# Performance work log

Hardware: AMD Instinct MI355X
Metric: run time of the kernel (lower is better)

## Reference

```python
import math
import jax, jax.numpy as jnp
from jax import lax


D_MODEL = 2048
BATCH = 8
SEQ = 4096
DEPTH = 1

SSM_WIDTH = D_MODEL // 2
SSM_GROUP = 16
SSM_N_GROUPS = SSM_WIDTH // SSM_GROUP
SSM_STATE = 64
ATTN_HEAD_DIM = 64
ATTN_Q_HEADS = (D_MODEL - SSM_WIDTH) // ATTN_HEAD_DIM
ATTN_KV_HEADS = 4
ATTN_REP = ATTN_Q_HEADS // ATTN_KV_HEADS
ATTN_Q_WIDTH = ATTN_Q_HEADS * ATTN_HEAD_DIM
ATTN_KV_WIDTH = ATTN_KV_HEADS * ATTN_HEAD_DIM
WINDOW = 128
MIX_WIDTH = SSM_WIDTH + ATTN_Q_WIDTH
IN_PROJ_WIDTH = SSM_WIDTH + ATTN_Q_WIDTH + 2 * ATTN_KV_WIDTH
REL_BUCKETS = 32
REL_MAX_DIST = 128
MEM_LEN = 256
MEM_HEADS = 4
MEM_HEAD_DIM = 128
MEM_WIDTH = MEM_HEADS * MEM_HEAD_DIM
PEER_HEADS = 8
PEER_N_KEYS = 128
PEER_N_EXPERTS = PEER_N_KEYS * PEER_N_KEYS
PEER_TOPK = 16
PEER_KEY_DIM = 256
PEER_HALF = PEER_KEY_DIM // 2
PEER_TOKEN_BLOCK = 128
NORM_EPS = 1e-6
DT_MIN = 1e-3
DT_MAX = 1e-1


F32 = jnp.float32


def rmsnorm(x, g):
    x32 = x.astype(F32)
    y = x32 * lax.rsqrt(jnp.mean(x32 * x32, axis=-1, keepdims=True) + NORM_EPS)
    return (y * g.astype(F32)).astype(x.dtype)


def s5_mixer(u, lam_re, lam_im, b_re, b_im, c_re, c_im, d, log_dt, w_glu, b_glu):
    bsz, L, _ = u.shape
    lam = lax.complex(lam_re.astype(F32), lam_im.astype(F32))
    dt = jnp.exp(log_dt.astype(F32))[:, None]
    lam_bar = jnp.exp(lam * dt)
    b = lax.complex(b_re.astype(F32), b_im.astype(F32))
    b_bar = ((lam_bar - 1.0) / lam)[..., None] * b
    c = lax.complex(c_re.astype(F32), c_im.astype(F32))
    ug = u.astype(F32).reshape(bsz, L, SSM_N_GROUPS, SSM_GROUP)

    def combine(left, right):
        a_l, s_l = left
        a_r, s_r = right
        return a_r * a_l, a_r * s_l + s_r

    def scan_one(u_seq):
        bu = jnp.einsum('gph,lgh->lgp', b_bar, u_seq.astype(jnp.complex64))
        a = jnp.broadcast_to(lam_bar, bu.shape)
        _, states = lax.associative_scan(combine, (a, bu), axis=0)
        return jnp.einsum('ghp,lgp->lgh', c, states).real

    y = lax.map(scan_one, ug) + d.astype(F32)[None, None] * ug
    y = jax.nn.gelu(y.reshape(bsz, L, SSM_WIDTH))
    return y * jax.nn.sigmoid(y @ w_glu.astype(F32) + b_glu.astype(F32))


def t5_bucket(dist):
    max_exact = REL_BUCKETS // 2
    d_f = jnp.maximum(dist, 1).astype(F32)
    large = max_exact + (jnp.log(d_f / max_exact) / math.log(REL_MAX_DIST / max_exact)
                         * (REL_BUCKETS - max_exact)).astype(jnp.int32)
    large = jnp.minimum(large, REL_BUCKETS - 1)
    return jnp.where(dist < max_exact, dist, large)


def sliding_window_gqa_sinks(q, k, v, sinks, rel_bias):
    bsz, L = q.shape[0], q.shape[1]
    nb = L // WINDOW
    qb = q.reshape(bsz, nb, WINDOW, ATTN_KV_HEADS, ATTN_REP, ATTN_HEAD_DIM)

    def windows(t):
        tp = jnp.pad(t, ((0, 0), (WINDOW, 0), (0, 0), (0, 0)))
        tp = tp.reshape(bsz, nb + 1, WINDOW, ATTN_KV_HEADS, ATTN_HEAD_DIM)
        return jnp.concatenate([tp[:, :-1], tp[:, 1:]], axis=2)

    kw = windows(k)
    vw = windows(v)
    scores = jnp.einsum('bnqgrd,bnkgd->bngrqk', qb, kw).astype(F32) * (ATTN_HEAD_DIM ** -0.5)
    qi = jnp.arange(WINDOW)[:, None]
    kj = jnp.arange(2 * WINDOW)[None, :]
    dist = qi + WINDOW - kj
    in_window = (dist >= 0) & (dist < WINDOW)
    key_pos = jnp.arange(nb)[:, None, None] * WINDOW + kj[None] - WINDOW
    valid = in_window[None] & (key_pos >= 0)
    bias = rel_bias.astype(F32)[t5_bucket(jnp.clip(dist, 0, WINDOW - 1))]
    bias = bias.transpose(2, 0, 1).reshape(ATTN_KV_HEADS, ATTN_REP, WINDOW, 2 * WINDOW)
    scores = jnp.where(valid[None, :, None, None], scores + bias[None, None], -jnp.inf)
    sink = jnp.broadcast_to(
        sinks.astype(F32).reshape(ATTN_KV_HEADS, ATTN_REP)[None, None, :, :, None, None],
        scores.shape[:-1] + (1,))
    p = jax.nn.softmax(jnp.concatenate([scores, sink], axis=-1), axis=-1)[..., :-1]
    out = jnp.einsum('bngrqk,bnkgd->bnqgrd', p.astype(vw.dtype), vw)
    return out.reshape(bsz, L, ATTN_Q_WIDTH)


def memory_cross_attention(hn, mem_n, w_cq, w_ckv, w_co):
    bsz, L, _ = hn.shape
    q = (hn @ w_cq).reshape(bsz, L, MEM_HEADS, MEM_HEAD_DIM)
    kv = (mem_n @ w_ckv).reshape(bsz, mem_n.shape[1], 2, MEM_HEADS, MEM_HEAD_DIM)
    k = kv[:, :, 0]
    v = kv[:, :, 1]
    s = jnp.einsum('blhd,bmhd->bhlm', q, k).astype(F32) * (MEM_HEAD_DIM ** -0.5)
    p = jax.nn.softmax(s, axis=-1)
    o = jnp.einsum('bhlm,bmhd->blhd', p.astype(v.dtype), v).reshape(bsz, L, MEM_WIDTH)
    return o @ w_co


def peer_ffn(hn, w_q, sub_keys, u_tab, v_tab):
    bsz, L, D = hn.shape
    tokens = hn.reshape(-1, PEER_TOKEN_BLOCK, D)

    def block(xb):
        T = xb.shape[0]
        q = (xb @ w_q).reshape(T, PEER_HEADS, 2, PEER_HALF)
        s = jnp.einsum('thcd,hckd->thck', q, sub_keys).astype(F32)
        s_top, i_top = lax.top_k(s, PEER_TOPK)
        cand = s_top[:, :, 0, :, None] + s_top[:, :, 1, None, :]
        cand_idx = i_top[:, :, 0, :, None] * PEER_N_KEYS + i_top[:, :, 1, None, :]
        best, pos = lax.top_k(cand.reshape(T, PEER_HEADS, PEER_TOPK * PEER_TOPK), PEER_TOPK)
        idx = jnp.take_along_axis(cand_idx.reshape(T, PEER_HEADS, PEER_TOPK * PEER_TOPK), pos, axis=-1)
        g = jax.nn.softmax(best, axis=-1)
        act = jax.nn.gelu(jnp.einsum('td,thkd->thk', xb, u_tab[idx]).astype(F32))
        coef = (g * act).astype(xb.dtype)
        return jnp.einsum('thk,thkd->td', coef, v_tab[idx])

    return lax.map(block, tokens).reshape(bsz, L, D)


def setup_inputs(seed: int = 0) -> dict:
    key = jax.random.key(seed)
    ks = jax.random.split(key, 32)
    nrm = lambda k, shape, s: jax.random.normal(k, shape, F32) * s
    G, P, H = SSM_N_GROUPS, SSM_STATE, SSM_GROUP
    x = jax.random.normal(ks[0], (BATCH, SEQ, D_MODEL), F32)
    mem = jax.random.normal(ks[1], (BATCH, MEM_LEN, D_MODEL), F32)
    rel_bias = nrm(ks[2], (REL_BUCKETS, ATTN_Q_HEADS), 0.5)
    norm_mix = 1.0 + nrm(ks[3], (DEPTH, D_MODEL), 0.02)
    w_in = nrm(ks[4], (DEPTH, D_MODEL, IN_PROJ_WIDTH), D_MODEL ** -0.5)
    n_idx = jnp.arange(P, dtype=F32)
    ssm_lambda_re = -0.5 + nrm(ks[5], (DEPTH, G, P), 0.01)
    ssm_lambda_im = math.pi * n_idx[None, None] + nrm(ks[6], (DEPTH, G, P), 0.01)
    ssm_b_re = nrm(ks[7], (DEPTH, G, P, H), (2 * H) ** -0.5)
    ssm_b_im = nrm(ks[8], (DEPTH, G, P, H), (2 * H) ** -0.5)
    ssm_c_re = nrm(ks[9], (DEPTH, G, H, P), (2 * P) ** -0.5)
    ssm_c_im = nrm(ks[10], (DEPTH, G, H, P), (2 * P) ** -0.5)
    ssm_d = nrm(ks[11], (DEPTH, G, H), 1.0)
    ssm_log_dt = jax.random.uniform(ks[12], (DEPTH, G), F32, math.log(DT_MIN), math.log(DT_MAX))
    ssm_w_glu = nrm(ks[13], (DEPTH, SSM_WIDTH, SSM_WIDTH), SSM_WIDTH ** -0.5)
    ssm_b_glu = nrm(ks[14], (DEPTH, SSM_WIDTH), 0.01)
    attn_sinks = nrm(ks[15], (DEPTH, ATTN_Q_HEADS), 1.0)
    w_out = nrm(ks[16], (DEPTH, MIX_WIDTH, D_MODEL), MIX_WIDTH ** -0.5)
    norm_cross = 1.0 + nrm(ks[17], (DEPTH, D_MODEL), 0.02)
    norm_mem = 1.0 + nrm(ks[18], (DEPTH, D_MODEL), 0.02)
    w_cq = nrm(ks[19], (DEPTH, D_MODEL, MEM_WIDTH), D_MODEL ** -0.5)
    w_ckv = nrm(ks[20], (DEPTH, D_MODEL, 2 * MEM_WIDTH), D_MODEL ** -0.5)
    w_co = nrm(ks[21], (DEPTH, MEM_WIDTH, D_MODEL), MEM_WIDTH ** -0.5)
    norm_ffn = 1.0 + nrm(ks[22], (DEPTH, D_MODEL), 0.02)
    peer_w_q = nrm(ks[23], (DEPTH, D_MODEL, PEER_HEADS * PEER_KEY_DIM), D_MODEL ** -0.5)
    peer_sub_keys = nrm(ks[24], (DEPTH, PEER_HEADS, 2, PEER_N_KEYS, PEER_HALF), PEER_HALF ** -0.5)
    peer_u = nrm(ks[25], (DEPTH, PEER_N_EXPERTS, D_MODEL), D_MODEL ** -0.5)
    peer_v = nrm(ks[26], (DEPTH, PEER_N_EXPERTS, D_MODEL), 0.1)
    norm_final = 1.0 + nrm(ks[27], (D_MODEL,), 0.02)
    return {'x': x, 'mem': mem, 'rel_bias': rel_bias, 'norm_mix': norm_mix, 'w_in': w_in,
            'ssm_lambda_re': ssm_lambda_re, 'ssm_lambda_im': ssm_lambda_im,
            'ssm_b_re': ssm_b_re, 'ssm_b_im': ssm_b_im, 'ssm_c_re': ssm_c_re, 'ssm_c_im': ssm_c_im,
            'ssm_d': ssm_d, 'ssm_log_dt': ssm_log_dt, 'ssm_w_glu': ssm_w_glu, 'ssm_b_glu': ssm_b_glu,
            'attn_sinks': attn_sinks, 'w_out': w_out, 'norm_cross': norm_cross, 'norm_mem': norm_mem,
            'w_cq': w_cq, 'w_ckv': w_ckv, 'w_co': w_co, 'norm_ffn': norm_ffn,
            'peer_w_q': peer_w_q, 'peer_sub_keys': peer_sub_keys, 'peer_u': peer_u, 'peer_v': peer_v,
            'norm_final': norm_final}


def reference(x, mem, rel_bias, norm_mix, w_in, ssm_lambda_re, ssm_lambda_im, ssm_b_re, ssm_b_im,
              ssm_c_re, ssm_c_im, ssm_d, ssm_log_dt, ssm_w_glu, ssm_b_glu, attn_sinks, w_out,
              norm_cross, norm_mem, w_cq, w_ckv, w_co, norm_ffn, peer_w_q, peer_sub_keys,
              peer_u, peer_v, norm_final):
    bsz, L, _ = x.shape
    h = x
    for l in range(DEPTH):
        proj = rmsnorm(h, norm_mix[l]) @ w_in[l]
        u_ssm = proj[..., :SSM_WIDTH]
        o = SSM_WIDTH
        q = proj[..., o:o + ATTN_Q_WIDTH].reshape(bsz, L, ATTN_Q_HEADS, ATTN_HEAD_DIM)
        o += ATTN_Q_WIDTH
        k = proj[..., o:o + ATTN_KV_WIDTH].reshape(bsz, L, ATTN_KV_HEADS, ATTN_HEAD_DIM)
        o += ATTN_KV_WIDTH
        v = proj[..., o:o + ATTN_KV_WIDTH].reshape(bsz, L, ATTN_KV_HEADS, ATTN_HEAD_DIM)
        y_ssm = s5_mixer(u_ssm, ssm_lambda_re[l], ssm_lambda_im[l], ssm_b_re[l], ssm_b_im[l],
                         ssm_c_re[l], ssm_c_im[l], ssm_d[l], ssm_log_dt[l], ssm_w_glu[l], ssm_b_glu[l])
        y_attn = sliding_window_gqa_sinks(q, k, v, attn_sinks[l], rel_bias)
        y_mix = jnp.concatenate([y_ssm.astype(h.dtype), y_attn.astype(h.dtype)], axis=-1)
        h = h + y_mix @ w_out[l]
        h = h + memory_cross_attention(rmsnorm(h, norm_cross[l]), rmsnorm(mem, norm_mem[l]),
                                       w_cq[l], w_ckv[l], w_co[l])
        h = h + peer_ffn(rmsnorm(h, norm_ffn[l]), peer_w_q[l], peer_sub_keys[l], peer_u[l], peer_v[l])
    return rmsnorm(h, norm_final)
```

## Files before the change

### kernel.hip

```cpp
#include <hip/hip_runtime.h>
#include <cstdio>
#include <cstdint>
#ifndef ONE_LAUNCH
#define ONE_LAUNCH 1
#endif
#define SN_HD __host__ __device__ __forceinline__
#ifndef SN_HD
#define SN_HD __host__ __device__ __forceinline__
#endif
typedef unsigned int u32;
SN_HD u32 sn_max(u32 a, u32 b) { return a > b ? a : b; }
SN_HD u32 sn_min(u32 a, u32 b) { return a < b ? a : b; }
SN_HD u32 f2key(float f) { u32 u = __builtin_bit_cast(u32, f); return (u & 0x80000000u) ? ~u : (u | 0x80000000u); }
SN_HD float key2f(u32 k) { u32 u = (k & 0x80000000u) ? (k & 0x7fffffffu) : ~k; return __builtin_bit_cast(float, u); }
template <int BASE> SN_HD void bitonic_merge16_desc(u32 (&v)[64]) {
#pragma unroll
    for (int j = 8; j > 0; j >>= 1) {
#pragma unroll
        for (int i = 0; i < 16; ++i) { const int l = i ^ j; if (l > i) { const u32 a = v[BASE + i], b = v[BASE + l]; v[BASE + i] = sn_max(a, b); v[BASE + l] = sn_min(a, b); } }
    }
}
template <int BASE> SN_HD void bitonic_sort16_desc(u32 (&v)[64]) {
#pragma unroll
    for (int k = 2; k <= 16; k <<= 1) {
// ... 492 lines not shown
                const int m = e >> 8, kk = e & 255, p = m & 63, ri = m >> 6, sg = kk >> 4, hp = kk & 15;
                const float ar = pwr[((15 - sg) * 64 + p) * 2], ai = pwr[((15 - sg) * 64 + p) * 2 + 1], xr = bbar[(p * 16 + hp) * 2], xi = bbar[(p * 16 + hp) * 2 + 1];
                Win[e] = (bf16)f2bf(ri ? (ar * xi + ai * xr) : (ar * xr - ai * xi));
            }
            for (int e = qt * 8192 + tid; e < (qt + 1) * 8192; e += NTHREADS) {
                const int mm = e >> 7, m = e & 127, tau = mm >> 4, h = mm & 15, p = m & 63, ri = m >> 6;
                const float ar = pwr[((tau + 1) * 64 + p) * 2], ai = pwr[((tau + 1) * 64 + p) * 2 + 1], cr = cc[(h * 64 + p) * 2], ci = cc[(h * 64 + p) * 2 + 1];
                Wout[e] = (bf16)f2bf(ri ? -(cr * ai + ci * ar) : (cr * ar - ci * ai));
            }
            for (int e = qt * 1024 + tid; e < (qt + 1) * 1024; e += NTHREADS) {
                const int j = e >> 8, h = (e >> 4) & 15, hp = e & 15; float s = 0.f;
                for (int p = 0; p < 64; ++p) { const float ar = pwr[(j * 64 + p) * 2], ai = pwr[(j * 64 + p) * 2 + 1], cr = cc[(h * 64 + p) * 2], ci = cc[(h * 64 + p) * 2 + 1];
                    const float wr = cr * ar - ci * ai, wi = cr * ai + ci * ar; s += wr * bbar[(p * 16 + hp) * 2] - wi * bbar[(p * 16 + hp) * 2 + 1]; }
                if (j == 0 && h == hp) s += dd[g * 16 + h];
                Kt[e] = (bf16)f2bf(s);
            }
            if (tid < 64 && qt == 0) { float* lamq = (float*)(ws + WS_S5_LAM) + g * 128; lamq[2 * tid] = pwr[(16 * 64 + tid) * 2]; lamq[2 * tid + 1] = pwr[(16 * 64 + tid) * 2 + 1]; }
        }
        __syncthreads();
    }
    {
        const float* rel_bias = P.in[2]; float* bt = (float*)(ws + WS_BIAS_TAB);
        for (int e = blockIdx.x * NTHREADS + tid; e < 2048; e += G * NTHREADS) {
            const int hq = e >> 7, dist = e & 127; int bucket = dist;
            if (dist >= 16) { int lg = 16 + (int)(logf((float)dist / 16.0f) / logf(8.0f) * 16.0f); bucket = lg < 31 ? lg : 31; }
            bt[e] = rel_bias[bucket * 16 + hq];
        }
    }
    {
        LAS float* scr = (LAS float*)(lds + wave * 16384);
        const int gw = blockIdx.x * NWAVES + wave, NGW = G * NWAVES;
        constexpr int I0 = 32 * 80, I1 = 16 * 32, I2 = 32 * 64, I3 = 32 * 16, I4 = 32 * 32, I5 = 8 * 64;
        for (int it = gw; it < I0 + I1 + I2 + I3 + I4 + I5; it += NGW) {
            int r = it;
            if (r < I0) { p0_transpose_item(P.in[4], 2048, 2560, (bf16*)(ws + WS_W_IN_T), scr, r, lane); continue; } r -= I0;
            if (r < I1) { p0_transpose_item(P.in[13], 1024, 1024, (bf16*)(ws + WS_W_GLU_T), scr, r, lane); continue; } r -= I1;
            if (r < I2) { p0_transpose_item(P.in[16], 2048, 2048, (bf16*)(ws + WS_W_OUT_T), scr, r, lane); continue; } r -= I2;
            if (r < I3) { p0_transpose_item(P.in[19], 2048, 512, (bf16*)(ws + WS_W_CQ_T), scr, r, lane, P.in[17]); continue; } r -= I3;
            if (r < I4) { p0_transpose_item(P.in[20], 2048, 1024, (bf16*)(ws + WS_W_CKV_T), scr, r, lane); continue; } r -= I4;
            p0_transpose_item(P.in[21], 512, 2048, (bf16*)(ws + WS_W_CO_T), scr, r, lane);
        }
        {
            f32x4 a[8], b[8];
#pragma unroll
            for (int j = 0; j < 8; ++j) { a[j] = ((const f32x4*)(P.in[0] + (size_t)gw * DM))[lane + 64 * j]; b[j] = ((const f32x4*)(P.in[0] + (size_t)(gw + NGW) * DM))[lane + 64 * j]; }
#pragma unroll 1
            for (int m = gw; m < NTOK; m += 2 * NGW) {
                const int mn = (m + 2 * NGW < NTOK) ? m + 2 * NGW : m;
                f32x4 na[8], nb[8];
#pragma unroll
                for (int j = 0; j < 8; ++j) { na[j] = ((const f32x4*)(P.in[0] + (size_t)mn * DM))[lane + 64 * j]; nb[j] = ((const f32x4*)(P.in[0] + (size_t)(mn + NGW) * DM))[lane + 64 * j]; }
                float s0 = 0.f, s1 = 0.f;
#pragma unroll
                for (int j = 0; j < 8; ++j) { s0 += (a[j].x * a[j].x + a[j].y * a[j].y) + (a[j].z * a[j].z + a[j].w * a[j].w); s1 += (b[j].x * b[j].x + b[j].y * b[j].y) + (b[j].z * b[j].z + b[j].w * b[j].w); }
                const float r0 = rsqrtf(wave_sum(s0) * (1.f / DM) + NORM_EPS), r1 = rsqrtf(wave_sum(s1) * (1.f / DM) + NORM_EPS);
                u32x2* o0 = (u32x2*)((bf16*)(ws + WS_HN) + (size_t)m * DM) + lane; u32x2* o1 = (u32x2*)((bf16*)(ws + WS_HN) + (size_t)(m + NGW) * DM) + lane;
#pragma unroll
                for (int j = 0; j < 8; ++j) { const f32x4 g = ((const f32x4*)P.in[3])[lane + 64 * j];
                    u32x2 w0, w1; w0.x = pk2(a[j].x * r0 * g.x, a[j].y * r0 * g.y); w0.y = pk2(a[j].z * r0 * g.z, a[j].w * r0 * g.w); w1.x = pk2(b[j].x * r1 * g.x, b[j].y * r1 * g.y); w1.y = pk2(b[j].z * r1 * g.z, b[j].w * r1 * g.w);
                    o0[64 * j] = w0; o1[64 * j] = w1; }
#pragma unroll
                for (int j = 0; j < 8; ++j) { a[j] = na[j]; b[j] = nb[j]; }
            }
        }
        for (int m = gw; m < 2048; m += NGW) rms_row_to_bf16(P.in[1] + (size_t)m * DM, P.in[18], (bf16*)(ws + WS_MEM_N) + (size_t)m * DM, lane);
    }
}

__device__ __forceinline__ void peer_quant_rows(const Ptrs& P, LAS unsigned char* lds, int wave, int lane, int first, int step, int r_hi) {
    unsigned char* ws = P.ws; (void)lds; (void)wave;
    if (first >= r_hi) return;
    typedef float v16f_t __attribute__((ext_vector_type(16)));
    const int lo4 = 128 * (lane >> 4) + (lane & 15);
#define PQ_SRC(r) (((r) >> 14) ? P.in[26] : P.in[25]) + (size_t)((r) & 16383) * DM
#define PQ_LOAD(V, r) { const f32x4* s4_ = (const f32x4*)(PQ_SRC(r)) + lo4; _Pragma("unroll") for (int q = 0; q < 8; ++q) V[q] = s4_[16 * q]; }
#define PQ_ROW(V, r) { const int t_ = (r) >> 14, e_ = (r) & 16383; float mx = 0.f; \
        if (t_ == 0) { _Pragma("unroll") for (int q = 0; q < 8; ++q) V[q] = V[q] * ((const f32x4*)P.in[22])[lo4 + 16 * q]; } \
        _Pragma("unroll") for (int q = 0; q < 8; ++q) mx = fmaxf(mx, fmaxf(fmaxf(fabsf(V[q].x), fabsf(V[q].y)), fmaxf(fabsf(V[q].z), fabsf(V[q].w)))); \
        _Pragma("unroll") for (int o = 1; o < 64; o <<= 1) mx = fmaxf(mx, __shfl_xor(mx, o)); \
        const float sc = mx > 0.f ? mx * (1.0f / 7.5f) : 1.0f, inv = 1.0f / sc; \
        v16f_t lo16, hi16; \
        _Pragma("unroll") for (int q = 0; q < 8; ++q) { lo16[2 * q] = V[q].x * inv; hi16[2 * q] = V[q].y * inv; lo16[2 * q + 1] = V[q].z * inv; hi16[2 * q + 1] = V[q].w * inv; } \
        const v6u_t wq = __builtin_amdgcn_cvt_scalef32_2xpk16_fp6_f32(lo16, hi16, 1.0f);        \
        unsigned char* dst = ws + (t_ ? WS_PEER_V : WS_PEER_U) + (size_t)(lane >> 4) * PEER_SLICE_BYTES + (size_t)e_ * PEER_SROW + (lane & 15) * 24; \
        *(u32x2*)(dst) = (u32x2){wq[0], wq[1]}; *(u32x2*)(dst + 8) = (u32x2){wq[2], wq[3]}; *(u32x2*)(dst + 16) = (u32x2){wq[4], wq[5]}; \
        if (lane == 0) ((float*)(ws + WS_PEER_SU))[2 * e_ + t_] = sc;        }
    f32x4 va[8], vb[8];
    { const int r1 = first + step < r_hi ? first + step : first; PQ_LOAD(va, first) PQ_LOAD(vb, r1) }
#pragma unroll 1
    for (int rr = first; rr < r_hi; rr += 2 * step) {
        const bool two = rr + step < r_hi;
        const int n0 = rr + 2 * step < r_hi ? rr + 2 * step : rr, n1 = rr + 3 * step < r_hi ? rr + 3 * step : n0;
        f32x4 na[8], nb[8];
        PQ_LOAD(na, n0) PQ_LOAD(nb, n1)
        PQ_ROW(va, rr)
        if (two) PQ_ROW(vb, rr + step)
#pragma unroll
        for (int q = 0; q < 8; ++q) { va[q] = na[q]; vb[q] = nb[q]; }
    }
#undef PQ_SRC
#undef PQ_LOAD
#undef PQ_ROW
}

__device__ __forceinline__ void phase_norm(const float* h, const float* gain, bf16* hn, int G) {
    const int lane = threadIdx.x & 63, wave = __builtin_amdgcn_readfirstlane(threadIdx.x >> 6);
    for (int m = blockIdx.x * NWAVES + wave; m < NTOK; m += G * NWAVES) rms_row_to_bf16(h + (size_t)m * DM, gain, hn + (size_t)m * DM, lane);
}

__device__ __forceinline__ void phase_s5(const Ptrs& P, LAS unsigned char* lds, int G) {
    const int tid = threadIdx.x, l = tid & 63, w = __builtin_amdgcn_readfirstlane(tid >> 6);
    unsigned char* ws = P.ws;
    const bf16* U = (const bf16*)(ws + WS_U); bf16* Y = (bf16*)(ws + WS_YPRE);
    LAS unsigned char* U_l = lds;
    LAS float* S_l = (LAS float*)(lds + 33792);
    LAS bf16* Xs_l = (LAS bf16*)(lds + 33792 + 33280);
    LAS float* Eseg = (LAS float*)(lds + 33792 + 33280 + 17408);
    LAS float* Gcar = (LAS float*)(lds + 33792 + 33280 + 17408 + 4096);
    const int l15 = l & 15, l4 = l >> 4;
    const int uoff = l15 * 528 + (l >> 5) * 32 + (l4 & 1) * 16;
    for (int it = blockIdx.x; it < 512; it += G) {
        const int b = it >> 6, g = it & 63;
        const bf16* Win = (const bf16*)(ws + WS_S5_WIN) + (size_t)g * 32768; const bf16* Wout = (const bf16*)(ws + WS_S5_WOUT) + (size_t)g * 32768; const bf16* Kt = (const bf16*)(ws + WS_S5_K) + (size_t)g * 4096;
        const float* lamq = (const float*)(ws + WS_S5_LAM) + g * 128;
        const bf16* Ug = U + (size_t)(b * 64 + g) * 65536;
        const int p = tid & 63, seg = tid >> 6;
        const float lqr = lamq[2 * p], lqi = lamq[2 * p + 1];
        float l8r = lqr, l8i = lqi;
#pragma unroll
        for (int i = 0; i < 3; ++i) { const float t = l8r * l8r - l8i * l8i; l8i = 2.f * l8r * l8i; l8r = t; }
        __syncthreads();
        if (tid < 64) { Gcar[2 * tid] = 0.f; Gcar[2 * tid + 1] = 0.f; }
#pragma unroll 1
        for (int ps = 0; ps < 4; ++ps) {
#pragma unroll
            for (int i = 0; i < 4; ++i) { const int e = tid + 512 * i, t = e >> 1;
                *(LAS u32x4*)(U_l + (t >> 4) * 528 + (t & 15) * 32 + (e & 1) * 16) = *(const u32x4*)(Ug + (size_t)ps * 16384 + e * 8); }
            bf16x8 Aw[8];
#pragma unroll
            for (int ks = 0; ks < 8; ++ks) Aw[ks] = *(const bf16x8*)(Win + (16 * w + l15) * 256 + 32 * ks + 8 * l4);
            __syncthreads();
#pragma unroll
            for (int cb = 0; cb < 4; ++cb) {
                f32x4 acc = (f32x4){0.f, 0.f, 0.f, 0.f};
#pragma unroll
                for (int ks = 0; ks < 8; ++ks) { const bf16x8 Bf = *(const LAS bf16x8*)(U_l + cb * 8448 + uoff + 64 * ks); acc = MFMA16(Aw[ks], Bf, acc); }
#pragma unroll
                for (int r = 0; r < 4; ++r) S_l[(16 * w + 4 * l4 + r) * 65 + cb * 16 + l15] = acc[r];
            }
            __syncthreads();
            {
                float er = 0.f, ei = 0.f; const int c0 = seg * 8;
#pragma unroll
                for (int i = 0; i < 8; ++i) { const int c = c0 + i; const float sr = S_l[p * 65 + c], si = S_l[(64 + p) * 65 + c];
                    const float t = lqr * er - lqi * ei + sr; ei = lqr * ei + lqi * er + si; er = t; S_l[p * 65 + c] = er; S_l[(64 + p) * 65 + c] = ei; }
                Eseg[(seg * 64 + p) * 2] = er; Eseg[(seg * 64 + p) * 2 + 1] = ei;
                __syncthreads();
                float gr = Gcar[((ps & 1) * 64 + p) * 2], gi = Gcar[((ps & 1) * 64 + p) * 2 + 1];
                for (int s = 0; s < seg; ++s) { const float t = l8r * gr - l8i * gi + Eseg[(s * 64 + p) * 2]; gi = l8r * gi + l8i * gr + Eseg[(s * 64 + p) * 2 + 1]; gr = t; }
                if (seg == 7) { Gcar[(((ps + 1) & 1) * 64 + p) * 2] = l8r * gr - l8i * gi + er; Gcar[(((ps + 1) & 1) * 64 + p) * 2 + 1] = l8r * gi + l8i * gr + ei; }
                float pr = 1.f, pi = 0.f;
#pragma unroll
                for (int i = 0; i < 8; ++i) { const int c = c0 + i;
                    float xr = pr * gr - pi * gi, xi = pr * gi + pi * gr;
                    if (i > 0) { xr += S_l[p * 65 + c - 1]; xi += S_l[(64 + p) * 65 + c - 1]; }
                    Xs_l[c * 136 + p] = (bf16)f2bf(xr); Xs_l[c * 136 + 64 + p] = (bf16)f2bf(xi);
                    const float t = pr * lqr - pi * lqi; pi = pr * lqi + pi * lqr; pr = t; }
            }
// ... 275 lines not shown
    __builtin_amdgcn_sched_barrier(0);
    peer_axpy6(B.v0, c0, acc); __builtin_amdgcn_sched_barrier(0);
    peer_axpy6(B.v1, c1, acc); __builtin_amdgcn_sched_barrier(0);
}
#define XB_TMO      128
#define XB_XCNT(j)  (256  + 64 * (j))
#define XB_XSUB(j)  (1280 + 64 * (j))
#define XB_XGEN(j)  (2304 + 64 * (j))
#define XB_TOP      3328
#define XB_TOPGEN   3392
#define XCD_BAR_WORDS 3456
#define XB_SPIN_CAP (1u << 20)
__device__ __forceinline__ unsigned xb_ld(unsigned* p)              { return __hip_atomic_load(p, __ATOMIC_RELAXED, __HIP_MEMORY_SCOPE_AGENT); }
__device__ __forceinline__ unsigned xb_add(unsigned* p, unsigned v) { return __hip_atomic_fetch_add(p, v, __ATOMIC_RELAXED, __HIP_MEMORY_SCOPE_AGENT); }
__device__ __forceinline__ unsigned xb_xcc_id() { return (unsigned)__builtin_amdgcn_s_getreg((3 << 11) | 20) & 0xFu; }
#define XB_SPIN(cond, bar) do { unsigned _sp = 0; while (cond) { __builtin_amdgcn_s_sleep(1); \
    if ((++_sp & 255u) == 0u) { if (xb_ld(&(bar)[XB_TMO])) break; if (_sp > XB_SPIN_CAP) { atomicAdd(&(bar)[XB_TMO], 1u); break; } } } } while (0)
struct XcdBarrier { unsigned* bar; unsigned x; volatile LAS unsigned* st; };
__device__ __forceinline__ XcdBarrier xcd_barrier_post(unsigned* bar, volatile LAS unsigned* st) {
    XcdBarrier b; b.bar = bar; b.x = xb_xcc_id(); b.st = st;
    if (threadIdx.x == 0) (void)xb_add(&bar[XB_XCNT(b.x)], 1u);
    return b;
}
__device__ __forceinline__ void xcd_barrier_complete(unsigned* bar, unsigned x, unsigned& nloc, unsigned& nx) {
    const unsigned G = gridDim.x * gridDim.y * gridDim.z;
    unsigned sum, cnt, mine, sp = 0u;
    for (;;) {
        sum = 0u; cnt = 0u; mine = 0u;
#pragma unroll
        for (unsigned j = 0; j < 16; ++j) { const unsigned c = xb_ld(&bar[XB_XCNT(j)]); sum += c; cnt += (c > 0u) ? 1u : 0u; mine = (j == x) ? c : mine; }
        if (sum == G) break;
        __builtin_amdgcn_s_sleep(1);
        if ((++sp & 255u) == 0u) { if (xb_ld(&bar[XB_TMO])) break; if (sp > XB_SPIN_CAP) { atomicAdd(&bar[XB_TMO], 1u); break; } }
    }
    nloc = mine > 0u ? mine : 1u; nx = cnt > 0u ? cnt : 1u;
}
__device__ __forceinline__ void xcd_barrier(const XcdBarrier& b) {
    asm volatile("s_waitcnt vmcnt(0)" ::: "memory");
    __syncthreads();
    if (threadIdx.x == 0) {
        unsigned* bar = b.bar;
        __builtin_amdgcn_s_waitcnt(0);
        unsigned nloc = b.st[0], nx = b.st[1];
        if (nloc == 0u) { xcd_barrier_complete(bar, b.x, nloc, nx); b.st[0] = nloc; b.st[1] = nx; }
        const unsigned old = xb_add(&bar[XB_XSUB(b.x)], 1u);
        const unsigned gen = old / nloc;
        if (old + 1u == (gen + 1u) * nloc) {
            __builtin_amdgcn_fence(__ATOMIC_RELEASE, "agent");
            asm volatile("s_waitcnt vmcnt(0)" ::: "memory");
            const unsigned og = xb_add(&bar[XB_TOP], 1u);
            const unsigned tg = og / nx;
            if (og + 1u == (tg + 1u) * nx) xb_add(&bar[XB_TOPGEN], 1u);
            else XB_SPIN(xb_ld(&bar[XB_TOPGEN]) == tg, bar);
            __builtin_amdgcn_fence(__ATOMIC_ACQUIRE, "agent");
            xb_add(&bar[XB_XGEN(b.x)], 1u);
            asm volatile("s_waitcnt vmcnt(0)" ::: "memory");
        } else {
            XB_SPIN(xb_ld(&bar[XB_XGEN(b.x)]) == gen, bar);
            __builtin_amdgcn_fence(__ATOMIC_ACQUIRE, "agent");
            asm volatile("s_waitcnt vmcnt(0)" ::: "memory");
        }
    }
    __syncthreads();
}

template <int CTRL> __device__ __forceinline__ float dpp_f(float v) { return __int_as_float(__builtin_amdgcn_update_dpp(0, __float_as_int(v), CTRL, 0xF, 0xF, true)); }
__device__ __forceinline__ float row16_reduce8(const float (&d)[8], int ch) {
    const bool b0 = ch & 1, b1 = ch & 2;
    float e[4], f[2];
#pragma unroll
    for (int j = 0; j < 4; ++j) { const float keep = b0 ? d[2 * j + 1] : d[2 * j], give = b0 ? d[2 * j] : d[2 * j + 1]; e[j] = keep + dpp_f<0xB1>(give); }
#pragma unroll
    for (int m = 0; m < 2; ++m) { const float keep = b1 ? e[2 * m + 1] : e[2 * m], give = b1 ? e[2 * m] : e[2 * m + 1]; f[m] = keep + dpp_f<0x4E>(give); }
#pragma unroll
    for (int m = 0; m < 2; ++m) { f[m] += dpp_f<0x128>(f[m]); f[m] += dpp_f<0x124>(f[m]); }
    return (ch & 4) ? f[1] : f[0];
}
struct PeerHalf { v6u_t w0, w1, w2, w3, w4, w5, w6, w7; };
__device__ __forceinline__ void peer_q_ids(int (&el)[8], const int* p  ) {
#pragma unroll
    for (int st = 0; st < 8; ++st) el[st] = p[4 * st];
}
template <class RS> __device__ __forceinline__ void peer_q_issue(PeerHalf& B, const RS& rs, const int (&el)[8], int ch) {
#define PH_LD(st) ({ const int vo_ = el[st] * PEER_SROW + ch * 24; \
        const u32x4 a_ = __builtin_bit_cast(u32x4, __builtin_amdgcn_raw_buffer_load_b128(rs, vo_, 0, 0)); const u32x2 b_ = __builtin_bit_cast(u32x2, __builtin_amdgcn_raw_buffer_load_b64(rs, vo_ + 16, 0, 0)); \
        (v6u_t){a_.x, a_.y, a_.z, a_.w, b_.x, b_.y}; })
    B.w0 = PH_LD(0); B.w1 = PH_LD(1); B.w2 = PH_LD(2); B.w3 = PH_LD(3); B.w4 = PH_LD(4); B.w5 = PH_LD(5); B.w6 = PH_LD(6); B.w7 = PH_LD(7);
#undef PH_LD
}
__device__ __forceinline__ void peer_q_dots(const PeerHalf& B, const u32 (&xs)[16], LAS float* pd  , int ch) {
    float d[8], old[8];
#pragma unroll
    for (int st = 0; st < 8; ++st) old[st] = pd[4 * st];
    d[0] = peer_dot6(B.w0, xs); __builtin_amdgcn_sched_barrier(0); d[1] = peer_dot6(B.w1, xs); __builtin_amdgcn_sched_barrier(0);
    d[2] = peer_dot6(B.w2, xs); __builtin_amdgcn_sched_barrier(0); d[3] = peer_dot6(B.w3, xs); __builtin_amdgcn_sched_barrier(0);
    d[4] = peer_dot6(B.w4, xs); __builtin_amdgcn_sched_barrier(0); d[5] = peer_dot6(B.w5, xs); __builtin_amdgcn_sched_barrier(0);
    d[6] = peer_dot6(B.w6, xs); __builtin_amdgcn_sched_barrier(0); d[7] = peer_dot6(B.w7, xs); __builtin_amdgcn_sched_barrier(0);
#pragma unroll
    for (int o = 1; o < 16; o <<= 1)
#pragma unroll
        for (int st = 0; st < 8; ++st) d[st] += __shfl_xor(d[st], o);
    if (ch == 0) {
#pragma unroll
        for (int st = 0; st < 8; ++st) pd[4 * st] = old[st] + d[st];
    }
}
__device__ __forceinline__ void peer_q_axpy(const PeerHalf& B, const LAS float* pd  , v32f_t& acc) {
    float cf[8];
#pragma unroll
    for (int st = 0; st < 8; ++st) cf[st] = pd[4 * st];
    peer_axpy6v(B.w0, cf[0], acc); __builtin_amdgcn_sched_barrier(0); peer_axpy6v(B.w1, cf[1], acc); __builtin_amdgcn_sched_barrier(0);
    peer_axpy6v(B.w2, cf[2], acc); __builtin_amdgcn_sched_barrier(0); peer_axpy6v(B.w3, cf[3], acc); __builtin_amdgcn_sched_barrier(0);
    peer_axpy6v(B.w4, cf[4], acc); __builtin_amdgcn_sched_barrier(0); peer_axpy6v(B.w5, cf[5], acc); __builtin_amdgcn_sched_barrier(0);
    peer_axpy6v(B.w6, cf[6], acc); __builtin_amdgcn_sched_barrier(0); peer_axpy6v(B.w7, cf[7], acc); __builtin_amdgcn_sched_barrier(0);
}
#define PH_LD1(st) ({ const int vo_ = el[st] * PEER_SROW + ch * 24; \
        const u32x4 a_ = __builtin_bit_cast(u32x4, __builtin_amdgcn_raw_buffer_load_b128(rs, vo_, 0, 0)); const u32x2 b_ = __builtin_bit_cast(u32x2, __builtin_amdgcn_raw_buffer_load_b64(rs, vo_ + 16, 0, 0)); \
        (v6u_t){a_.x, a_.y, a_.z, a_.w, b_.x, b_.y}; })
template <class RS> __device__ __forceinline__ void peer_q_issue_dots(PeerHalf& N, const RS& rs, const int (&el)[8], const PeerHalf& B, const u32 (&xs)[16], LAS float* pd, int ch) {
    float d[8];
    const float old = pd[4 * (ch & 7)];
    N.w0 = PH_LD1(0); d[0] = peer_dot6(B.w0, xs); __builtin_amdgcn_sched_barrier(0); N.w1 = PH_LD1(1); d[1] = peer_dot6(B.w1, xs); __builtin_amdgcn_sched_barrier(0);
    N.w2 = PH_LD1(2); d[2] = peer_dot6(B.w2, xs); __builtin_amdgcn_sched_barrier(0); N.w3 = PH_LD1(3); d[3] = peer_dot6(B.w3, xs); __builtin_amdgcn_sched_barrier(0);
    N.w4 = PH_LD1(4); d[4] = peer_dot6(B.w4, xs); __builtin_amdgcn_sched_barrier(0); N.w5 = PH_LD1(5); d[5] = peer_dot6(B.w5, xs); __builtin_amdgcn_sched_barrier(0);
    N.w6 = PH_LD1(6); d[6] = peer_dot6(B.w6, xs); __builtin_amdgcn_sched_barrier(0); N.w7 = PH_LD1(7); d[7] = peer_dot6(B.w7, xs); __builtin_amdgcn_sched_barrier(0);
    const float tot = row16_reduce8(d, ch);
    if (ch < 8) pd[4 * ch] = old + tot;
}
template <class RS> __device__ __forceinline__ void peer_q_issue_axpy(PeerHalf& N, const RS& rs, const int (&el)[8], int ch, const PeerHalf& B, const LAS float* pd, v32f_t& acc) {
    float cf[8];
#pragma unroll
    for (int st = 0; st < 8; ++st) cf[st] = pd[4 * st];
    N.w0 = PH_LD1(0); peer_axpy6v(B.w0, cf[0], acc); __builtin_amdgcn_sched_barrier(0); N.w1 = PH_LD1(1); peer_axpy6v(B.w1, cf[1], acc); __builtin_amdgcn_sched_barrier(0);
    N.w2 = PH_LD1(2); peer_axpy6v(B.w2, cf[2], acc); __builtin_amdgcn_sched_barrier(0); N.w3 = PH_LD1(3); peer_axpy6v(B.w3, cf[3], acc); __builtin_amdgcn_sched_barrier(0);
    N.w4 = PH_LD1(4); peer_axpy6v(B.w4, cf[4], acc); __builtin_amdgcn_sched_barrier(0); N.w5 = PH_LD1(5); peer_axpy6v(B.w5, cf[5], acc); __builtin_amdgcn_sched_barrier(0);
    N.w6 = PH_LD1(6); peer_axpy6v(B.w6, cf[6], acc); __builtin_amdgcn_sched_barrier(0); N.w7 = PH_LD1(7); peer_axpy6v(B.w7, cf[7], acc); __builtin_amdgcn_sched_barrier(0);
}
#undef PH_LD1
__device__ __forceinline__ void phase_peer(const Ptrs& P, LAS unsigned char* lds, int G, const XcdBarrier* bar) {
    const int tid = threadIdx.x, l = tid & 63, w = __builtin_amdgcn_readfirstlane(tid >> 6);
    unsigned char* ws = P.ws;
    const bf16* HN = (const bf16*)(ws + WS_HN); const float* SUV = (const float*)(ws + WS_PEER_SU);
    const int* TI = (const int*)(ws + WS_TK_IDX); const float* TG = (const float*)(ws + WS_TK_G); float* out = P.out; const float* gfin = P.in[27]; const float* PS = (const float*)(ws + WS_PS);
    LAS float* PD = (LAS float*)(lds + w * 8192);
    LAS float* SS = (LAS float*)(lds + 65536 + w * 64);
    const int es = l >> 4, ch = l & 15, stride = G * NWAVES, tok0 = blockIdx.x * NWAVES + w;
    (void)bar;
    if (l < 16) SS[l] = 0.f;
#pragma unroll
    for (int q = 0; q < 8; ++q) *(LAS f32x4*)(PD + 4 * l + 256 * q) = (f32x4){0.f, 0.f, 0.f, 0.f};
#pragma unroll 1
    for (int s = 0; s < 4; ++s) {
        const auto rsU = __builtin_amdgcn_make_buffer_rsrc((void*)(ws + WS_PEER_U + (size_t)s * PEER_SLICE_BYTES), 0, (int)PEER_SLICE_BYTES, 0x00020000);
        PeerHalf A, B;
        int elA[8], elB[8];
        u32 xs[16];
#pragma unroll
        for (int q = 0; q < 8; ++q) { const u32x2 a = *(const u32x2*)(HN + (size_t)tok0 * DM + 512 * s + 64 * q + 4 * ch); xs[2 * q] = a.x; xs[2 * q + 1] = a.y; }
        peer_q_ids(elA, TI + (size_t)tok0 * 128 + es); peer_q_ids(elB, TI + (size_t)tok0 * 128 + 32 + es);
        peer_q_issue(A, rsU, elA, ch);
#pragma unroll 1
        for (int i = 0; i < 16; ++i) {
            const size_t tok = (size_t)(tok0 + i * stride), ntok = (size_t)(tok0 + (i < 15 ? i + 1 : i) * stride);
            u32 nxs[16];
#pragma unroll
            for (int q = 0; q < 8; ++q) { const u32x2 a = *(const u32x2*)(HN + ntok * DM + 512 * s + 64 * q + 4 * ch); nxs[2 * q] = a.x; nxs[2 * q + 1] = a.y; }
            peer_q_ids(elA, TI + tok * 128 + 64 + es);   __builtin_amdgcn_sched_barrier(0);   peer_q_issue_dots(B, rsU, elB, A, xs, PD + i * 128 + es, ch);
            peer_q_ids(elB, TI + tok * 128 + 96 + es);   __builtin_amdgcn_sched_barrier(0);   peer_q_issue_dots(A, rsU, elA, B, xs, PD + i * 128 + 32 + es, ch);
            peer_q_ids(elA, TI + ntok * 128 + es);   __builtin_amdgcn_sched_barrier(0);   peer_q_issue_dots(B, rsU, elB, A, xs, PD + i * 128 + 64 + es, ch);
            peer_q_ids(elB, TI + ntok * 128 + 32 + es);   __builtin_amdgcn_sched_barrier(0);   peer_q_issue_dots(A, rsU, elA, B, xs, PD + i * 128 + 96 + es, ch);
#pragma unroll
            for (int q = 0; q < 16; ++q) xs[q] = nxs[q];
        }
    }
#pragma unroll 1
    for (int i = 0; i < 16; ++i) {
        const size_t tok = (size_t)(tok0 + i * stride);
        const float rn = __builtin_amdgcn_rsqf(wave_sum(l < 32 ? PS[tok * 32 + l] : 0.f) * (1.0f / 2048.0f) + NORM_EPS);
#pragma unroll
        for (int hh = 0; hh < 2; ++hh) { const int k = 64 * hh + l; const int e = TI[tok * 128 + k]; const float g = TG[tok * 128 + k]; const f32x2 sc = *(const f32x2*)(SUV + 2 * e);
            PD[i * 128 + k] = g * gelu_tanh(PD[i * 128 + k] * sc.x * rn) * sc.y; }
    }
#pragma unroll 1
    for (int s = 0; s < 4; ++s) {
        const auto rsV = __builtin_amdgcn_make_buffer_rsrc((void*)(ws + WS_PEER_V + (size_t)s * PEER_SLICE_BYTES), 0, (int)PEER_SLICE_BYTES, 0x00020000);
        PeerHalf A, B;
        int elA[8], elB[8];
        peer_q_ids(elA, TI + (size_t)tok0 * 128 + es); peer_q_ids(elB, TI + (size_t)tok0 * 128 + 32 + es);
        peer_q_issue(A, rsV, elA, ch);
#pragma unroll 1
        for (int i = 0; i < 16; ++i) {
            const size_t tok = (size_t)(tok0 + i * stride), ntok = (size_t)(tok0 + (i < 15 ? i + 1 : i) * stride);
            u32x2 hw[2];
#pragma unroll
            for (int j = 0; j < 2; ++j) hw[j] = *(const u32x2*)(HN + tok * DM + 512 * s + 64 * (2 * es + j) + 4 * ch);
            v32f_t acc;
#pragma unroll
            for (int c = 0; c < 32; ++c) acc[c] = 0.f;
            peer_q_ids(elA, TI + tok * 128 + 64 + es);   __builtin_amdgcn_sched_barrier(0);   peer_q_issue_axpy(B, rsV, elB, ch, A, PD + i * 128 + es, acc);
            peer_q_ids(elB, TI + tok * 128 + 96 + es);   __builtin_amdgcn_sched_barrier(0);   peer_q_issue_axpy(A, rsV, elA, ch, B, PD + i * 128 + 32 + es, acc);
            peer_q_ids(elA, TI + ntok * 128 + es);   __builtin_amdgcn_sched_barrier(0);   peer_q_issue_axpy(B, rsV, elB, ch, A, PD + i * 128 + 64 + es, acc);
            peer_q_ids(elB, TI + ntok * 128 + 32 + es);   __builtin_amdgcn_sched_barrier(0);   peer_q_issue_axpy(A, rsV, elA, ch, B, PD + i * 128 + 96 + es, acc);
            float r1[16], r2[8];
#pragma unroll
            for (int c = 0; c < 16; ++c) { const auto pp = __builtin_amdgcn_permlane32_swap(__float_as_uint(acc[c]), __float_as_uint(acc[c + 16]), false, false); r1[c] = __uint_as_float(pp[0]) + __uint_as_float(pp[1]); }
#pragma unroll
            for (int c = 0; c < 8; ++c) { const auto pp = __builtin_amdgcn_permlane16_swap(__float_as_uint(r1[c]), __float_as_uint(r1[c + 8]), false, false); r2[c] = __uint_as_float(pp[0]) + __uint_as_float(pp[1]); }
            float ss = 0.f;
            {
                float* op = out + tok * DM + 512 * s + 128 * es + 4 * ch;
#pragma unroll
                for (int j = 0; j < 2; ++j) {
                    const f32x4 o0 = {r2[4 * j] + bflo(hw[j].x), r2[4 * j + 1] + bfhi(hw[j].x), r2[4 * j + 2] + bflo(hw[j].y), r2[4 * j + 3] + bfhi(hw[j].y)};
                    ss += (o0[0] * o0[0] + o0[1] * o0[1]) + (o0[2] * o0[2] + o0[3] * o0[3]);
                    *(f32x4*)(op + 64 * j) = o0; }
            }
            ss = wave_sum(ss);
            if (l == 0) SS[i] += ss;
        }
    }
    asm volatile("s_waitcnt vmcnt(0) lgkmcnt(0)" ::: "memory");
#pragma unroll 1
    for (int i = 0; i < 16; ++i) {
        const size_t tok = (size_t)(tok0 + i * stride);
        const float r = rsqrtf(SS[i] * (1.f / DM) + NORM_EPS);
        f32x4* op = (f32x4*)(out + tok * DM);
#pragma unroll
        for (int j = 0; j < 8; ++j) { const f32x4 ga = ((const f32x4*)gfin)[l + 64 * j]; const f32x4 o = op[l + 64 * j]; op[l + 64 * j] = (f32x4){o.x * r * ga.x, o.y * r * ga.y, o.z * r * ga.z, o.w * r * ga.w}; }
    }
}

struct Params { const float* in[28]; float* out; unsigned char* ws; int ph_lo, ph_hi; };
constexpr int N_PHASES = 13;
#ifndef STOP_AFTER
#define STOP_AFTER 12
#endif

__global__ void __launch_bounds__(NTHREADS, 2) mega(Params prm) {
    extern __shared__ __attribute__((aligned(16))) unsigned char lds_raw[];
    LAS unsigned char* lds = (LAS unsigned char*)lds_raw;
    const int G = gridDim.x;
    Ptrs P;
#pragma unroll
    for (int i = 0; i < 28; ++i) P.in[i] = prm.in[i];
    P.out = prm.out; P.ws = prm.ws;
    unsigned char* ws = prm.ws;
    const int lo = prm.ph_lo, hi = prm.ph_hi;
#ifndef PHMASK
#define PHMASK 0x1fff
#endif
#define IN(k) (((PHMASK >> (k)) & 1) && lo <= (k) && (k) < hi)
#if ONE_LAUNCH
    volatile LAS unsigned* bst = (volatile LAS unsigned*)(lds + LDS_BYTES - 64);
    if (threadIdx.x == 0) { bst[0] = 0u; bst[1] = 0u; }
    __syncthreads();
    const XcdBarrier bar = xcd_barrier_post((unsigned*)(ws + WS_CTL), bst);
#define SEAM(k) do { if (IN(k) && IN((k) + 1)) xcd_barrier(bar); } while (0)
#ifndef PEER_SYNC
#define PEER_SYNC 0
#endif
#define PEER_BAR (PEER_SYNC ? &bar : (const XcdBarrier*)nullptr)
#else
#define SEAM(k) do { } while (0)
#define PEER_BAR ((const XcdBarrier*)nullptr)
#endif
    bf16* HN = (bf16*)(ws + WS_HN);
    if (IN(0)) { phase_prologue(P, lds, G); }
    SEAM(0);
    if (IN(1)) {
        __syncthreads();
        { pg8::Gemm g{HN, (const bf16*)(ws + WS_W_IN_T), NTOK, 2560, 2048}; pg8::StaticOrder S; S.init(NTOK, 2560, G, (int)blockIdx.x);
          pg8::EpiInProj E{(bf16*)(ws + WS_U), (bf16*)(ws + WS_Q), (bf16*)(ws + WS_K), (bf16*)(ws + WS_V)};
          pg8::gemm_phase<pg8::EpiInProj, pg8::StaticOrder, PG8_ALIGN, PG8_SP2>(lds, g, S, E); }
        __syncthreads();
        { pg8::Gemm g{(const bf16*)(ws + WS_MEM_N), (const bf16*)(ws + WS_W_CKV_T), 2048, 1024, 2048}; pg8::StaticOrder S; S.init(2048, 1024, G, (int)blockIdx.x);
          pg8::EpiBf16Plain E{(bf16*)(ws + WS_KV_C), 1024};
          pg8::gemm_phase<pg8::EpiBf16Plain, pg8::StaticOrder, PG8_ALIGN, PG8_SP2>(lds, g, S, E); }
        __syncthreads();
        {
            const int wv = __builtin_amdgcn_readfirstlane(threadIdx.x >> 6), ln = threadIdx.x & 63;
            constexpr int R1 = 32768;
            if (blockIdx.x >= 32) peer_quant_rows(P, lds, wv, ln, ((int)blockIdx.x - 32) * NWAVES + wv, (G - 32) * NWAVES, R1);
            else peer_quant_rows(P, lds, wv, ln, R1 + (int)blockIdx.x * NWAVES + wv, 32 * NWAVES, 32768);
        }
    }
    SEAM(1);
    if (IN(2)) {
#ifndef NO_S5
        __syncthreads(); phase_s5(P, lds, G);
#endif
#ifndef NO_SWA
        __syncthreads(); phase_swa(P, lds, G);
#endif
    }
    SEAM(2);
    if (IN(3)) {
        __syncthreads();
        pg8::Gemm g{(const bf16*)(ws + WS_YPRE), (const bf16*)(ws + WS_W_GLU_T), NTOK, 1024, 1024}; pg8::StaticOrder S; S.init(NTOK, 1024, G, (int)blockIdx.x);
        pg8::EpiGlu E{(bf16*)(ws + WS_YMIX), 2048, (const bf16*)(ws + WS_YPRE), 1024, P.in[14]};
        pg8::gemm_phase<pg8::EpiGlu, pg8::StaticOrder, PG8_ALIGN, PG8_SP2>(lds, g, S, E);
    }
    SEAM(3);
    if (IN(4)) {
        __syncthreads();
        pg8::Gemm g{(const bf16*)(ws + WS_YMIX), (const bf16*)(ws + WS_W_OUT_T), NTOK, 2048, 2048}; pg8::StaticOrder S; S.init(NTOK, 2048, G, (int)blockIdx.x);
        pg8::EpiResBf16<false> E{HN, P.in[0], (float*)(ws + WS_PS)};
        pg8::gemm_phase<pg8::EpiResBf16<false>, pg8::StaticOrder, PG8_ALIGN, PG8_SP2>(lds, g, S, E);
    }
    SEAM(4);
    if (IN(6)) {
        __syncthreads();
// ... 64 lines not shown
```

Measured before the change: 2.814 ms.

## Re-layout fp6 PEER expert rows for coalesced loads and prefetch epilogue loads

Changes the fp6 quantized PEER expert row layout so each lane's 16-byte chunk is contiguous across lanes, with the remaining 8-byte chunks in a separate contiguous region. Writers and both buffer-load macros are updated to match, which should coalesce the gathered expert-row reads. The gelu/scale pass now batches index, gate and scale loads for 8 tokens at a time before computing. The final RMSNorm pass prefetches the next token's output row and hoists the gamma loads. Together these target gather latency in the PEER phase, at the cost of more registers.

```diff
diff --git a/kernel.hip b/kernel.hip
--- a/kernel.hip
+++ b/kernel.hip
@@ -598,8 +598,9 @@
         v16f_t lo16, hi16; \
         _Pragma("unroll") for (int q = 0; q < 8; ++q) { lo16[2 * q] = V[q].x * inv; hi16[2 * q] = V[q].y * inv; lo16[2 * q + 1] = V[q].z * inv; hi16[2 * q + 1] = V[q].w * inv; } \
         const v6u_t wq = __builtin_amdgcn_cvt_scalef32_2xpk16_fp6_f32(lo16, hi16, 1.0f);        \
-        unsigned char* dst = ws + (t_ ? WS_PEER_V : WS_PEER_U) + (size_t)(lane >> 4) * PEER_SLICE_BYTES + (size_t)e_ * PEER_SROW + (lane & 15) * 24; \
-        *(u32x2*)(dst) = (u32x2){wq[0], wq[1]}; *(u32x2*)(dst + 8) = (u32x2){wq[2], wq[3]}; *(u32x2*)(dst + 16) = (u32x2){wq[4], wq[5]}; \
+        unsigned char* dst = ws + (t_ ? WS_PEER_V : WS_PEER_U) + (size_t)(lane >> 4) * PEER_SLICE_BYTES + (size_t)e_ * PEER_SROW; \
+          \
+        *(u32x4*)(dst + 16 * (lane & 15)) = (u32x4){wq[0], wq[1], wq[2], wq[3]}; *(u32x2*)(dst + 256 + 8 * (lane & 15)) = (u32x2){wq[4], wq[5]}; \
         if (lane == 0) ((float*)(ws + WS_PEER_SU))[2 * e_ + t_] = sc;        }
     f32x4 va[8], vb[8];
     { const int r1 = first + step < r_hi ? first + step : first; PQ_LOAD(va, first) PQ_LOAD(vb, r1) }
@@ -1041,8 +1042,8 @@
     for (int st = 0; st < 8; ++st) el[st] = p[4 * st];
 }
 template <class RS> __device__ __forceinline__ void peer_q_issue(PeerHalf& B, const RS& rs, const int (&el)[8], int ch) {
-#define PH_LD(st) ({ const int vo_ = el[st] * PEER_SROW + ch * 24; \
-        const u32x4 a_ = __builtin_bit_cast(u32x4, __builtin_amdgcn_raw_buffer_load_b128(rs, vo_, 0, 0)); const u32x2 b_ = __builtin_bit_cast(u32x2, __builtin_amdgcn_raw_buffer_load_b64(rs, vo_ + 16, 0, 0)); \
+#define PH_LD(st) ({ const int vo_ = el[st] * PEER_SROW; \
+        const u32x4 a_ = __builtin_bit_cast(u32x4, __builtin_amdgcn_raw_buffer_load_b128(rs, vo_ + 16 * ch, 0, 0)); const u32x2 b_ = __builtin_bit_cast(u32x2, __builtin_amdgcn_raw_buffer_load_b64(rs, vo_ + 256 + 8 * ch, 0, 0)); \
         (v6u_t){a_.x, a_.y, a_.z, a_.w, b_.x, b_.y}; })
     B.w0 = PH_LD(0); B.w1 = PH_LD(1); B.w2 = PH_LD(2); B.w3 = PH_LD(3); B.w4 = PH_LD(4); B.w5 = PH_LD(5); B.w6 = PH_LD(6); B.w7 = PH_LD(7);
 #undef PH_LD
@@ -1073,8 +1074,8 @@
     peer_axpy6v(B.w4, cf[4], acc); __builtin_amdgcn_sched_barrier(0); peer_axpy6v(B.w5, cf[5], acc); __builtin_amdgcn_sched_barrier(0);
     peer_axpy6v(B.w6, cf[6], acc); __builtin_amdgcn_sched_barrier(0); peer_axpy6v(B.w7, cf[7], acc); __builtin_amdgcn_sched_barrier(0);
 }
-#define PH_LD1(st) ({ const int vo_ = el[st] * PEER_SROW + ch * 24; \
-        const u32x4 a_ = __builtin_bit_cast(u32x4, __builtin_amdgcn_raw_buffer_load_b128(rs, vo_, 0, 0)); const u32x2 b_ = __builtin_bit_cast(u32x2, __builtin_amdgcn_raw_buffer_load_b64(rs, vo_ + 16, 0, 0)); \
+#define PH_LD1(st) ({ const int vo_ = el[st] * PEER_SROW; \
+        const u32x4 a_ = __builtin_bit_cast(u32x4, __builtin_amdgcn_raw_buffer_load_b128(rs, vo_ + 16 * ch, 0, 0)); const u32x2 b_ = __builtin_bit_cast(u32x2, __builtin_amdgcn_raw_buffer_load_b64(rs, vo_ + 256 + 8 * ch, 0, 0)); \
         (v6u_t){a_.x, a_.y, a_.z, a_.w, b_.x, b_.y}; })
 template <class RS> __device__ __forceinline__ void peer_q_issue_dots(PeerHalf& N, const RS& rs, const int (&el)[8], const PeerHalf& B, const u32 (&xs)[16], LAS float* pd, int ch) {
     float d[8];
@@ -1133,12 +1134,20 @@
         }
     }
 #pragma unroll 1
-    for (int i = 0; i < 16; ++i) {
-        const size_t tok = (size_t)(tok0 + i * stride);
-        const float rn = __builtin_amdgcn_rsqf(wave_sum(l < 32 ? PS[tok * 32 + l] : 0.f) * (1.0f / 2048.0f) + NORM_EPS);
-#pragma unroll
-        for (int hh = 0; hh < 2; ++hh) { const int k = 64 * hh + l; const int e = TI[tok * 128 + k]; const float g = TG[tok * 128 + k]; const f32x2 sc = *(const f32x2*)(SUV + 2 * e);
-            PD[i * 128 + k] = g * gelu_tanh(PD[i * 128 + k] * sc.x * rn) * sc.y; }
+    for (int hb = 0; hb < 2; ++hb) {
+        int ce[8][2]; float cg[8][2], cps[8];
+#pragma unroll
+        for (int j = 0; j < 8; ++j) { const size_t tok = (size_t)(tok0 + (8 * hb + j) * stride);
+            cps[j] = l < 32 ? PS[tok * 32 + l] : 0.f;
+            ce[j][0] = TI[tok * 128 + l]; ce[j][1] = TI[tok * 128 + 64 + l]; cg[j][0] = TG[tok * 128 + l]; cg[j][1] = TG[tok * 128 + 64 + l]; }
+        f32x2 csc[8][2];
+#pragma unroll
+        for (int j = 0; j < 8; ++j) { csc[j][0] = *(const f32x2*)(SUV + 2 * ce[j][0]); csc[j][1] = *(const f32x2*)(SUV + 2 * ce[j][1]); }
+#pragma unroll
+        for (int j = 0; j < 8; ++j) { const int i = 8 * hb + j;
+            const float rn = __builtin_amdgcn_rsqf(wave_sum(cps[j]) * (1.0f / 2048.0f) + NORM_EPS);
+#pragma unroll
+            for (int hh = 0; hh < 2; ++hh) { const int k = 64 * hh + l; PD[i * 128 + k] = cg[j][hh] * gelu_tanh(PD[i * 128 + k] * csc[j][hh].x * rn) * csc[j][hh].y; } }
     }
 #pragma unroll 1
     for (int s = 0; s < 4; ++s) {
@@ -1179,13 +1188,24 @@
         }
     }
     asm volatile("s_waitcnt vmcnt(0) lgkmcnt(0)" ::: "memory");
+    {
+        f32x4 ga[8], cur[8];
+#pragma unroll
+        for (int j = 0; j < 8; ++j) { ga[j] = ((const f32x4*)gfin)[l + 64 * j]; cur[j] = ((const f32x4*)(out + (size_t)tok0 * DM))[l + 64 * j]; }
 #pragma unroll 1
-    for (int i = 0; i < 16; ++i) {
-        const size_t tok = (size_t)(tok0 + i * stride);
-        const float r = rsqrtf(SS[i] * (1.f / DM) + NORM_EPS);
-        f32x4* op = (f32x4*)(out + tok * DM);
-#pragma unroll
-        for (int j = 0; j < 8; ++j) { const f32x4 ga = ((const f32x4*)gfin)[l + 64 * j]; const f32x4 o = op[l + 64 * j]; op[l + 64 * j] = (f32x4){o.x * r * ga.x, o.y * r * ga.y, o.z * r * ga.z, o.w * r * ga.w}; }
+        for (int i = 0; i < 16; ++i) {
+            const size_t tok = (size_t)(tok0 + i * stride), ntok = (size_t)(tok0 + (i < 15 ? i + 1 : i) * stride);
+            f32x4 nxt[8];
+#pragma unroll
+            for (int j = 0; j < 8; ++j) nxt[j] = ((const f32x4*)(out + ntok * DM))[l + 64 * j];
+            const float r = rsqrtf(SS[i] * (1.f / DM) + NORM_EPS);
+            f32x4* op = (f32x4*)(out + tok * DM);
+            if (i == 15) asm volatile("s_waitcnt vmcnt(0)" ::: "memory");
+#pragma unroll
+            for (int j = 0; j < 8; ++j) { const f32x4 o = cur[j]; op[l + 64 * j] = (f32x4){o.x * r * ga[j].x, o.y * r * ga[j].y, o.z * r * ga[j].z, o.w * r * ga[j].w}; }
+#pragma unroll
+            for (int j = 0; j < 8; ++j) cur[j] = nxt[j];
+        }
     }
 }
 
```

Measured after the change: 2.806 ms. About the same (-0.3%).
